# Performance work log

Hardware: AMD Instinct MI355X
Metric: run time of the kernel (lower is better)

The kernel has to match this reference:

```python
import jax, jax.numpy as jnp
from jax import lax
import numpy as np

D_MODEL = 1024
BATCH = 8
SEQ = 2048
DEPTH = 2
DEC_BATCH = 128
DEC_SEQ = 8

H_A = 6
DK_A = 64
DV_A = 64
QK_A = H_A * DK_A
W_A = H_A * DV_A
CONV_A = 4
W_B = 256
LRU_BLOCKS = 4
LRU_BLOCK = W_B // LRU_BLOCKS
CONV_B = 4
LRU_C = 8.0
H_C = 6
DK_C = 32
DV_C = 64
QK_C = H_C * DK_C
W_C = H_C * DV_C
GLA_RANK = 16
GLA_TAU = 16.0
D_MIX = W_A + W_B + W_C
CHUNK = 64
D_FF = 2816
CONV_F = 3
ALPHA = (2.0 * DEPTH) ** 0.25
BETA_INIT = (8.0 * DEPTH) ** -0.25
EPS = 1e-6

SPLIT_SIZES = (QK_A, QK_A, W_A, W_A, H_A, H_A,
               W_B, W_B,
               QK_C, QK_C, W_C, W_C, GLA_RANK)
D_IN = sum(SPLIT_SIZES)
SPLIT_POINTS = tuple(int(s) for s in np.cumsum(SPLIT_SIZES)[:-1])
CONV_A_WIDTH = 2 * QK_A + W_A


def layer_norm(x, g, b):
    xf = x.astype(jnp.float32)
    mu = xf.mean(-1, keepdims=True)
    var = jnp.square(xf - mu).mean(-1, keepdims=True)
    return ((xf - mu) * lax.rsqrt(var + EPS) * g.astype(jnp.float32) + b.astype(jnp.float32)).astype(x.dtype)


def head_rms_norm(o, g):
    return o * lax.rsqrt(jnp.mean(jnp.square(o), -1, keepdims=True) + EPS) * g.astype(jnp.float32)


def l2norm(x):
    xf = x.astype(jnp.float32)
    return xf * lax.rsqrt(jnp.sum(jnp.square(xf), -1, keepdims=True) + EPS)


def causal_dwconv(x, buf, w):
    width = w.shape[0]
    T = x.shape[1]
    xp = jnp.concatenate([buf.astype(x.dtype), x], axis=1)
    y = xp[:, 0:T] * w[0]
    for i in range(1, width):
        y = y + xp[:, i:i + T] * w[i]
    return y, xp[:, -(width - 1):]


def chunk_size(T):
    return CHUNK if T % CHUNK == 0 else T


def to_chunks(x, c):
    B, T, H, D = x.shape
    return x.reshape(B, T // c, c, H, D).transpose(1, 0, 3, 2, 4)


def from_chunks(x):
    n, B, H, c, D = x.shape
    return x.transpose(1, 0, 3, 2, 4).reshape(B, n * c, H, D)


def gated_delta_chunked(q, k, v, beta, g, s0):
    f32 = jnp.float32
    T = q.shape[1]
    dv = v.shape[-1]
    c = chunk_size(T)
    qc, kc, vc = (to_chunks(t.astype(f32), c) for t in (q, k, v))
    bc = to_chunks(beta.astype(f32)[..., None], c)[..., 0]
    gc = to_chunks(g.astype(f32)[..., None], c)[..., 0]
    incl = jnp.tril(jnp.ones((c, c), bool))
    strict = jnp.tril(jnp.ones((c, c), bool), -1)
    eye = jnp.eye(c, dtype=f32)

    def step(S, inp):
        qi, ki, vi, bi, gi = inp
        gcum = jnp.cumsum(gi, axis=-1)
        diff = gcum[..., :, None] - gcum[..., None, :]
        dec_incl = jnp.exp(jnp.where(incl, diff, -jnp.inf))
        dec_strict = jnp.where(strict, dec_incl, 0.0)
        kk = jnp.einsum('bhid,bhjd->bhij', ki, ki)
        lhs = eye + bi[..., :, None] * kk * dec_strict
        rhs = jnp.concatenate([bi[..., None] * vi, (bi * jnp.exp(gcum))[..., None] * ki], axis=-1)
        sol = lax.linalg.triangular_solve(lhs, rhs, left_side=True, lower=True, unit_diagonal=True)
        u, wk = sol[..., :dv], sol[..., dv:]
        w = u - jnp.einsum('bhik,bhkv->bhiv', wk, S)
        qk = jnp.einsum('bhid,bhjd->bhij', qi, ki) * dec_incl
        o = jnp.exp(gcum)[..., None] * jnp.einsum('bhik,bhkv->bhiv', qi, S) + jnp.einsum('bhij,bhjv->bhiv', qk, w)
        g_last = gcum[..., -1:]
        k_dec = ki * jnp.exp(g_last - gcum)[..., None]
        S_new = jnp.exp(g_last)[..., None] * S + jnp.einsum('bhjk,bhjv->bhkv', k_dec, w)
        return S_new, o

    S, o = lax.scan(step, s0.astype(f32), (qc, kc, vc, bc, gc))
    return from_chunks(o), S


def gla_chunked(q, k, v, logf, s0):
    f32 = jnp.float32
    T = q.shape[1]
    c = chunk_size(T)
    qc, kc, vc, fc = (to_chunks(t.astype(f32), c) for t in (q, k, v, logf))
    incl = jnp.tril(jnp.ones((c, c), bool))[..., None]

    def step(S, inp):
        qi, ki, vi, fi = inp
        b = jnp.cumsum(fi, axis=-2)
        diff = b[..., :, None, :] - b[..., None, :, :]
        dec = jnp.exp(jnp.where(incl, diff, -jnp.inf))
        att = jnp.einsum('bhik,bhjk,bhijk->bhij', qi, ki, dec)
        o = jnp.einsum('bhik,bhkv->bhiv', qi * jnp.exp(b), S) + jnp.einsum('bhij,bhjv->bhiv', att, vi)
        b_last = b[..., -1:, :]
        S_new = jnp.exp(b_last[..., 0, :])[..., None] * S + jnp.einsum('bhjk,bhjv->bhkv', ki * jnp.exp(b_last - b), vi)
        return S_new, o

    S, o = lax.scan(step, s0.astype(f32), (qc, kc, vc, fc))
    return from_chunks(o), S


def rg_lru(xc, h0, w_r, b_r, w_i, b_i, lam):
    f32 = jnp.float32
    B, T, _ = xc.shape
    xf = xc.astype(f32)
    xb = xf.reshape(B, T, LRU_BLOCKS, LRU_BLOCK)
    r = jax.nn.sigmoid(jnp.einsum('btnd,nde->btne', xb, w_r.astype(f32)).reshape(B, T, W_B) + b_r.astype(f32))
    i = jax.nn.sigmoid(jnp.einsum('btnd,nde->btne', xb, w_i.astype(f32)).reshape(B, T, W_B) + b_i.astype(f32))
    log_a = -LRU_C * r * jax.nn.softplus(-lam.astype(f32))
    a = jnp.exp(log_a)
    bx = jnp.sqrt(-jnp.expm1(2.0 * log_a)) * (i * xf)
    bx = bx.at[:, 0].add(a[:, 0] * h0.astype(f32))

    def combine(left, right):
        a1, b1 = left
        a2, b2 = right
        return a1 * a2, a2 * b1 + b2

    _, h = lax.associative_scan(combine, (a, bx), axis=1)
    return h, h[:, -1]


def conv_ffn(x, buf, w_up, conv_w, conv_b, w_down):
    up = x @ w_up
    gate, val = jnp.split(up, [D_FF], axis=-1)
    gate, buf_new = causal_dwconv(gate, buf, conv_w)
    h = jax.nn.gelu(gate + conv_b) * val
    return h @ w_down, buf_new


def _layer(x, st_dconv, st_delta, st_lconv, st_lru, st_gla, st_fconv,
           w_in, conv_a_w, a_log, dt_bias, norm_a_w, conv_b_w, conv_b_b,
           lru_w_r, lru_b_r, lru_w_i, lru_b_i, lru_lambda, gla_w2, gla_b2, norm_c_w,
           w_out, ln1_g, ln1_b, ffn_w_up, ffn_conv_w, ffn_conv_b, ffn_w_down, ln2_g, ln2_b):
    f32 = jnp.float32
    B, T, _ = x.shape
    proj = x @ w_in
    (qa, ka, va, za, ba, aa, xb, gb, qc, kc, vc, zc, lc) = jnp.split(proj, SPLIT_POINTS, axis=-1)

    qkv, dconv_new = causal_dwconv(jnp.concatenate([qa, ka, va], axis=-1), st_dconv, conv_a_w)
    qkv = jax.nn.silu(qkv)
    qa, ka, va = jnp.split(qkv, [QK_A, 2 * QK_A], axis=-1)
    qa = l2norm(qa.reshape(B, T, H_A, DK_A)) * DK_A ** -0.5
    ka = l2norm(ka.reshape(B, T, H_A, DK_A))
    va = va.reshape(B, T, H_A, DV_A)
    beta = jax.nn.sigmoid(ba.astype(f32))
    g = -jnp.exp(a_log.astype(f32)) * jax.nn.softplus(aa.astype(f32) + dt_bias.astype(f32))
    oa, delta_new = gated_delta_chunked(qa, ka, va, beta, g, st_delta)
    oa = head_rms_norm(oa, norm_a_w) * jax.nn.silu(za.reshape(B, T, H_A, DV_A).astype(f32))

    xb, lconv_new = causal_dwconv(xb, st_lconv, conv_b_w)
    ob, lru_new = rg_lru(xb + conv_b_b, st_lru, lru_w_r, lru_b_r, lru_w_i, lru_b_i, lru_lambda)
    ob = ob * jax.nn.gelu(gb.astype(f32))

    qc = qc.reshape(B, T, H_C, DK_C).astype(f32) * DK_C ** -0.5
    kc = kc.reshape(B, T, H_C, DK_C)
    vc = vc.reshape(B, T, H_C, DV_C)
    logf = jax.nn.log_sigmoid((lc @ gla_w2 + gla_b2).astype(f32)) / GLA_TAU
    oc, gla_new = gla_chunked(qc, kc, vc, logf.reshape(B, T, H_C, DK_C), st_gla)
    oc = head_rms_norm(oc, norm_c_w) * jax.nn.silu(zc.reshape(B, T, H_C, DV_C).astype(f32))

    heads = jnp.concatenate([oa.reshape(B, T, W_A), ob, oc.reshape(B, T, W_C)], axis=-1).astype(x.dtype)
    x = layer_norm(ALPHA * x + heads @ w_out, ln1_g, ln1_b)
    f, fconv_new = conv_ffn(x, st_fconv, ffn_w_up, ffn_conv_w, ffn_conv_b, ffn_w_down)
    x = layer_norm(ALPHA * x + f, ln2_g, ln2_b)
    return x, (dconv_new, delta_new, lconv_new, lru_new, gla_new, fconv_new)


def _trunk(x, states, weights):
    per_layer = []
    for l in range(DEPTH):
        x, st = _layer(x, *(s[l] for s in states), *(w[l] for w in weights))
        per_layer.append(st)
    stacked = tuple(jnp.stack([st[i] for st in per_layer]).astype(x.dtype) for i in range(len(states)))
    return x, stacked


def setup_inputs(seed: int = 0) -> dict:
    key = jax.random.key(seed)
    ks = iter(jax.random.split(key, 40))
    nrm = lambda shape, s: jax.random.normal(next(ks), shape, jnp.float32) * s
    L = DEPTH
    u_decay = jax.random.uniform(next(ks), (L, H_A), jnp.float32, 1.0, 16.0)
    dt = jnp.exp(jax.random.uniform(next(ks), (L, H_A), jnp.float32, np.log(1e-3), np.log(1e-1)))
    a8 = jax.random.uniform(next(ks), (L, W_B), jnp.float32, 0.9, 0.999)
    a1 = a8 ** (1.0 / LRU_C)
    return {
        'x_prompt': nrm((BATCH, SEQ, D_MODEL), 1.0),
        'x_sample': nrm((DEC_BATCH, DEC_SEQ, D_MODEL), 1.0),
        'state_delta_conv': nrm((L, DEC_BATCH, CONV_A - 1, CONV_A_WIDTH), 1.0),
        'state_delta': nrm((L, DEC_BATCH, H_A, DK_A, DV_A), 0.1),
        'state_lru_conv': nrm((L, DEC_BATCH, CONV_B - 1, W_B), 1.0),
        'state_lru': nrm((L, DEC_BATCH, W_B), 0.5),
        'state_gla': nrm((L, DEC_BATCH, H_C, DK_C, DV_C), 0.5),
        'state_ffn_conv': nrm((L, DEC_BATCH, CONV_F - 1, D_FF), 1.0),
        'w_in': nrm((L, D_MODEL, D_IN), D_MODEL ** -0.5),
        'conv_a_w': nrm((L, CONV_A, CONV_A_WIDTH), 0.5),
        'a_log': jnp.log(u_decay),
        'dt_bias': dt + jnp.log(-jnp.expm1(-dt)),
        'norm_a_w': 1.0 + nrm((L, DV_A), 0.1),
        'conv_b_w': nrm((L, CONV_B, W_B), 0.5),
        'conv_b_b': nrm((L, W_B), 0.02),
        'lru_w_r': nrm((L, LRU_BLOCKS, LRU_BLOCK, LRU_BLOCK), LRU_BLOCK ** -0.5),
        'lru_b_r': nrm((L, W_B), 0.02),
        'lru_w_i': nrm((L, LRU_BLOCKS, LRU_BLOCK, LRU_BLOCK), LRU_BLOCK ** -0.5),
        'lru_b_i': nrm((L, W_B), 0.02),
        'lru_lambda': jnp.log(a1) - jnp.log1p(-a1),
        'gla_w2': nrm((L, GLA_RANK, QK_C), GLA_RANK ** -0.5),
        'gla_b2': nrm((L, QK_C), 0.1),
        'norm_c_w': 1.0 + nrm((L, DV_C), 0.1),
        'w_out': nrm((L, D_MIX, D_MODEL), D_MIX ** -0.5 * BETA_INIT),
        'ln1_g': 1.0 + nrm((L, D_MODEL), 0.05),
        'ln1_b': nrm((L, D_MODEL), 0.02),
        'ffn_w_up': nrm((L, D_MODEL, 2 * D_FF), D_MODEL ** -0.5),
        'ffn_conv_w': nrm((L, CONV_F, D_FF), 0.5),
        'ffn_conv_b': nrm((L, D_FF), 0.02),
        'ffn_w_down': nrm((L, D_FF, D_MODEL), D_FF ** -0.5 * BETA_INIT),
        'ln2_g': 1.0 + nrm((L, D_MODEL), 0.05),
        'ln2_b': nrm((L, D_MODEL), 0.02),
    }


# ... rest of the reference not shown
```

## Files before the change

### kernel.hip

```cpp
#include <hip/hip_runtime.h>
#include <hip/hip_cooperative_groups.h>
#include <cstdio>
#include <cstdint>
namespace cg = cooperative_groups;
__device__ __forceinline__ int fresh_lane() { int x; asm volatile("v_mbcnt_lo_u32_b32 %0, -1, 0\n\tv_mbcnt_hi_u32_b32 %0, -1, %0" : "=v"(x)); return x; }
namespace pg8 {
#define PG8_LAS __attribute__((address_space(3)))
typedef unsigned short bf16_t;
typedef short bf16x8 __attribute__((ext_vector_type(8)));
typedef float f32x4 __attribute__((ext_vector_type(4)));
typedef unsigned u32x4 __attribute__((ext_vector_type(4)));
constexpr int BM = 256, BK = 64, HALF = 128, HTB = HALF * BK * 2  , STAGE_BYTES = 8 * HTB, NXCD = 8, WGM = 8;

__host__ __device__ __forceinline__ int lds_byte(int r, int c) { const int st = (r >> 4) * 2 + (c >> 5), rr = r & 15, cc = c & 31, ob = rr * 64 + cc * 2; return st * 1024 + (ob ^ (((ob >> 9) & 1) << 5)); }
__host__ __device__ __forceinline__ void stage_rc(int b, int& R, int& C) { const int st = b / 1024, sb = b % 1024, swz = sb ^ (((sb >> 9) & 1) << 5); R = (st >> 1) * 16 + swz / 64; C = (st & 1) * 32 + (swz % 64) / 2; }
__host__ __device__ __forceinline__ int perm32(int rho) { const int n = rho >> 4, i = rho & 15; return 8 * (i >> 2) + 4 * n + (i & 3); }

struct Unit { int pm, pn, k0, nt; };
struct Gemm { const bf16_t* A; const bf16_t* Bt; int M, N, K; };

struct StaticOrder {
    int nM, nN, nwg, G, c, knt;
    __host__ __device__ void init(int M, int N, int G_, int c_, int K_ = 1024) { nM = M / BM; nN = N / BM; nwg = nM * nN; G = G_; c = c_; knt = K_ / BK; }
    __host__ __device__ bool next(int i, Unit& u) const {
        const long L = (long)i * G + c; if (L >= nwg) return false;
        int wgid = (int)L; { const int q = nwg / NXCD, r = nwg % NXCD, xcd = wgid % NXCD, off = wgid / NXCD; wgid = (xcd < r ? xcd * (q + 1) : r * (q + 1) + (xcd - r) * q) + off; }
        const int nig = WGM * nN, gid = wgid / nig, fm = gid * WGM, gsz = (nM - fm) < WGM ? (nM - fm) : WGM;
        const int rem = wgid % nig; u.pm = fm + (rem & (gsz - 1)); u.pn = rem >> (31 - __builtin_clz(gsz)); u.k0 = 0; u.nt = knt; return true;
    }
    __device__ __forceinline__ void a_ready(const Unit&) const {}
    __device__ __forceinline__ void done(const Unit&) const {}
};

__device__ __forceinline__ unsigned cvt_pk_bf16(float lo, float hi) { unsigned r; asm volatile("v_cvt_pk_bf16_f32 %0, %1, %2" : "=v"(r) : "v"(lo), "v"(hi)); return r; }
struct TailOrder {
    StaticOrder so; int nsplit, G, c;
    __host__ __device__ void init(int G_, int c_, int K_) { so.init(16384, 1024, G_, c_, K_); nsplit = K_ / 256; G = G_; c = c_; }
    __host__ __device__ bool next(int i, Unit& u) const {
        const long L = (long)i * G + c;
        if (L < 256) return so.next(i, u);
        const int j = (int)L - 256; if (j >= 16 * nsplit) return false;
        const int ks = j % nsplit, uu = j / nsplit; u.pm = 64 + (uu >> 2); u.pn = uu & 3; u.k0 = ks * 256; u.nt = 4; return true;
    }
    __device__ __forceinline__ void a_ready(const Unit&) const {}
    __device__ __forceinline__ void done(const Unit&) const {}
};

typedef unsigned u32x2 __attribute__((ext_vector_type(2)));
__device__ __forceinline__ float gelu_tanh_f(float x) { const float t = 1.5957691216057308f * (x + 0.044715f * x * x * x); return x * __builtin_amdgcn_rcpf(1.0f + __expf(-t)); }

struct EpiProj {
    static constexpr bool PERM = true, AFTER_DRAIN = false;
    bf16_t* O; int ldc;
    __device__ __forceinline__ void operator()(const f32x4 (&acc)[2][2][4][2], const Unit& u, int wr, int wc, int fr, int fq) const {
        const int row0 = u.pm * BM + wr * 64 + fr, col0 = u.pn * BM + wc * 32 + 8 * fq;
#pragma unroll
        for (int ai = 0; ai < 2; ++ai)
#pragma unroll
            for (int m = 0; m < 4; ++m) { bf16_t* rowp = O + (size_t)(row0 + ai * HALF + m * 16) * ldc + col0;
#pragma unroll
                for (int bj = 0; bj < 2; ++bj) { const f32x4 v0 = acc[ai][bj][m][0], v1 = acc[ai][bj][m][1];
                    u32x4 w; w.x = cvt_pk_bf16(v0[0], v0[1]); w.y = cvt_pk_bf16(v0[2], v0[3]); w.z = cvt_pk_bf16(v1[0], v1[1]); w.w = cvt_pk_bf16(v1[2], v1[3]);
                    *(u32x4*)(rowp + bj * HALF) = w; } }
    }
};
template <bool RESB, bool OUTB> struct EpiResidT {
    static constexpr bool PERM = false, AFTER_DRAIN = false;
    const float* resP; float* out; float alpha; float* part; int nsplit; const bf16_t* resB; bf16_t* outB;
    __device__ __forceinline__ void operator()(const f32x4 (&acc)[2][2][4][2], const Unit& u, int wr, int wc, int fr, int fq) const {
        const int col0 = u.pn * BM + wc * 32 + 4 * fq;
        if (u.pm >= 64) {
            float* pt = part + (size_t)((((u.pm - 64) * 4 + u.pn) * nsplit) + (u.k0 >> 8)) * 65536;
#pragma unroll
            for (int ai = 0; ai < 2; ++ai)
#pragma unroll
                for (int m = 0; m < 4; ++m) { const unsigned ro = (unsigned)(ai * HALF + wr * 64 + m * 16 + fr) * 256u + (unsigned)(wc * 32 + 4 * fq);
#pragma unroll
                    for (int bj = 0; bj < 2; ++bj)
#pragma unroll
                        for (int n = 0; n < 2; ++n) *(f32x4*)(pt + (ro + (unsigned)(bj * HALF + n * 16))) = acc[ai][bj][m][n]; }
            return;
        }
#pragma unroll
        for (int ai = 0; ai < 2; ++ai)
#pragma unroll
            for (int m = 0; m < 4; ++m) { const unsigned ro = (unsigned)(u.pm * BM + ai * HALF + wr * 64 + m * 16 + fr) * 1024u + (unsigned)col0;
#pragma unroll
                for (int bj = 0; bj < 2; ++bj)
#pragma unroll
                    for (int n = 0; n < 2; ++n) { const unsigned o = ro + (unsigned)(bj * HALF + n * 16); f32x4 x; if constexpr (RESB) { const u32x2 rw = *(const u32x2*)(resB + o); x = (f32x4){__uint_as_float(rw.x << 16), __uint_as_float(rw.x & 0xffff0000u), __uint_as_float(rw.y << 16), __uint_as_float(rw.y & 0xffff0000u)}; } else x = *(const f32x4*)(resP + o);
                        const f32x4 y = x * alpha + acc[ai][bj][m][n];
// ... 198 lines not shown
__device__ __forceinline__ unsigned pk2(float lo, float hi) { return f2bf(lo) | (f2bf(hi) << 16); }
__device__ __forceinline__ float shidx(float v, int src) { return __int_as_float(__builtin_amdgcn_ds_bpermute(src << 2, __float_as_int(v))); }
__device__ __forceinline__ float shx(float v, int o, int lane) { return shidx(v, lane ^ o); }
__device__ __forceinline__ float wave_sum(float v, int lane) {
#pragma unroll
    for (int o = 1; o < 64; o <<= 1) v += shx(v, o, lane);
    return v;
}
__device__ __forceinline__ float sigm(float x) { return __builtin_amdgcn_rcpf(1.0f + __expf(-x)); }
__device__ __forceinline__ float siluf(float x) { return x * __builtin_amdgcn_rcpf(1.0f + __expf(-x)); }
__device__ __forceinline__ float softplusf(float x) { return x > 20.f ? x : log1pf(expf(x)); }
__device__ __forceinline__ float gelu_t(float x) { const float t = 1.5957691216057308f * (x + 0.044715f * x * x * x); return x * __builtin_amdgcn_rcpf(1.0f + __expf(-t)); }
__device__ __forceinline__ float rdlane(float v, int l) { return __int_as_float(__builtin_amdgcn_readlane(__float_as_int(v), l)); }
#define LDS_WAIT() asm volatile("s_waitcnt lgkmcnt(0)" ::: "memory")

template <int K> __device__ __forceinline__ f32x4 mma_lds(const LAS bf16* X1, int ld1, const LAS bf16* X2, int ld2, f32x4 acc, int lane) {
    const int r = lane & 15, q8 = (lane >> 4) * 8;
#pragma unroll
    for (int k0 = 0; k0 < K; k0 += 32) {
        const bf16x8 a = *(const LAS bf16x8*)(X1 + r * ld1 + k0 + q8);
        const bf16x8 b = *(const LAS bf16x8*)(X2 + r * ld2 + k0 + q8);
        acc = __builtin_amdgcn_mfma_f32_16x16x32_bf16(a, b, acc, 0, 0, 0);
    }
    return acc;
}

struct Args { const float* in[32]; float* out; unsigned char* ws; };
typedef const __attribute__((address_space(4))) Args CA;

__device__ __forceinline__ void transpose_item(const float* W, int K, int Nsrc, int mode, bf16* WT, LAS float* scr, int item, int nblk, int lane) {
    const int kb = item / nblk, nb = item % nblk, k0 = 64 * kb, n0 = 32 * nb;
    const int n = n0 + (lane & 31); int sc;
    if (mode == 0) sc = n;
    else if (mode == 1) sc = n < 1536 ? n : (n < 3216 ? n + 12 : (n < 3228 ? n - 1680 : -1));
    else { const int j = n & 255, pn = n >> 8; sc = j < 128 ? pn * 128 + j : 2816 + pn * 128 + (j - 128); }
#pragma unroll 8
    for (int i = 0; i < 32; ++i) { const int kk = 2 * i + (lane >> 5); scr[kk * 33 + (lane & 31)] = sc >= 0 ? W[(size_t)(k0 + kk) * Nsrc + sc] : 0.f; }
    LDS_WAIT();
    const int c = lane & 7;
#pragma unroll
    for (int j = 0; j < 4; ++j) { const int nn = (lane >> 3) + 8 * j; const LAS float* s = scr + (8 * c) * 33 + nn;
        v4u o; o.x = pk2(s[0 * 33], s[1 * 33]); o.y = pk2(s[2 * 33], s[3 * 33]); o.z = pk2(s[4 * 33], s[5 * 33]); o.w = pk2(s[6 * 33], s[7 * 33]);
        *(v4u*)(WT + (size_t)(n0 + nn) * K + k0 + 8 * c) = o; }
    LDS_WAIT();
}
__device__ __forceinline__ void convert_item(CA& A, LAS float* scr, int l, int it, int lane) {
    constexpr int I1 = 16 * 104, I2 = 16 * 32, I3 = 16 * 176;
    int r = it;
    if (r < I1) { transpose_item(A.in[8] + (size_t)l * D * 3228, D, 3228, 1, (bf16*)(A.ws + WS_WIN), scr, r, 104, lane); return; } r -= I1;
    if (r < I2) { transpose_item(A.in[23] + (size_t)l * D * D, D, D, 0, (bf16*)(A.ws + WS_WOUT), scr, r, 32, lane); return; } r -= I2;
    if (r < I3) { transpose_item(A.in[26] + (size_t)l * D * NUP, D, NUP, 2, (bf16*)(A.ws + WS_WUP), scr, r, 176, lane); return; } r -= I3;
    transpose_item(A.in[29] + (size_t)l * DFF * D, DFF, D, 0, (bf16*)(A.ws + WS_WDN), scr, r, 32, lane);
}
constexpr int CONV_A = 16 * 104 + 16 * 32 + 16 * 176, CONV_ALL = CONV_A + 44 * 32;
__device__ __forceinline__ void convert_weights(CA& A, LAS unsigned char* lds, int l, int first, int last, int gw, int NGW, int wave, int lane) {
    LAS float* scr = (LAS float*)(lds + wave * 16384);
    for (int it = first + gw; it < last; it += NGW) convert_item(A, scr, l, it, lane);
}
__device__ __forceinline__ void convert_weights_queue(CA& A, LAS unsigned char* lds, int l, unsigned* ctr, int wave, int lane) {
    LAS float* scr = (LAS float*)(lds + wave * 16384);
    for (;;) {
        unsigned it = 0u; if (lane == 0) it = __hip_atomic_fetch_add(ctr, 1u, __ATOMIC_RELAXED, __HIP_MEMORY_SCOPE_AGENT);
        it = (unsigned)__builtin_amdgcn_readfirstlane((int)it);
        if (it >= (unsigned)CONV_A) break;
        convert_item(A, scr, l, (int)it, lane);
    }
}
__device__ __forceinline__ void x_to_bf16(CA& A, int gw, int NGW, int lane) {
    bf16* XN = (bf16*)(A.ws + WS_XN);
    for (int m = gw; m < M; m += NGW) {
        const float* xr = m < MP ? A.in[0] + (size_t)m * D : A.in[1] + (size_t)(m - MP) * D;
        const f32x4* x4 = (const f32x4*)xr + lane; v2u* o = (v2u*)(XN + (size_t)m * D) + lane;
#pragma unroll
        for (int j = 0; j < 4; ++j) { const f32x4 v = x4[64 * j]; v2u w; w.x = pk2(v[0], v[1]); w.y = pk2(v[2], v[3]); o[64 * j] = w;
            if (m >= MP) ((f32x4*)(A.out + (size_t)m * D) + lane)[64 * j] = v * ALPHA; }
    }
}
template <int nsplit, bool INB> __device__ __forceinline__ void ln_load(CA& A, const float* part, const bf16* yb, int m, int lane, f32x4 (&v)[4]) {
    const f32x4* x4 = (const f32x4*)(A.out + (size_t)m * D) + lane;
    if (INB && m < MP) { const v2u* y2 = (const v2u*)(yb + (size_t)m * D) + lane;
#pragma unroll
        for (int j = 0; j < 4; ++j) { const v2u w = y2[64 * j]; v[j] = (f32x4){__uint_as_float(w.x << 16), __uint_as_float(w.x & 0xffff0000u), __uint_as_float(w.y << 16), __uint_as_float(w.y & 0xffff0000u)}; }
    } else {
#pragma unroll
        for (int j = 0; j < 4; ++j) v[j] = x4[64 * j]; }
    if (m >= MP) { const int pmq = (m - MP) >> 8, r = (m - MP) & 255;
#pragma unroll
        for (int j = 0; j < 4; ++j) { const float* pp = part + (size_t)((pmq * 4 + j) * nsplit) * 65536 + (size_t)r * 256 + 4 * lane;
            f32x4 pv[nsplit];
#pragma unroll
            for (int ks = 0; ks < nsplit; ++ks) pv[ks] = *(const f32x4*)(pp + (size_t)ks * 65536);
#pragma unroll
            for (int ks = 0; ks < nsplit; ++ks) v[j] = v[j] + pv[ks]; } }
}
template <bool WXN> __device__ __forceinline__ void ln_finish(CA& A, const float* g, const float* b, bool prescale, bool f32_prompt, int m, int lane, f32x4 (&v)[4]) {
    f32x4* x4 = (f32x4*)(A.out + (size_t)m * D) + lane; v2u* o = (v2u*)((bf16*)(A.ws + WS_XN) + (size_t)m * D) + lane;
    float s = 0.f;
#pragma unroll
    for (int j = 0; j < 4; ++j) s += (v[j][0] + v[j][1]) + (v[j][2] + v[j][3]);
    const float mean = wave_sum(s, lane) * (1.f / D); float s2 = 0.f;
#pragma unroll
    for (int j = 0; j < 4; ++j) { v[j] = v[j] - mean; s2 += (v[j][0] * v[j][0] + v[j][1] * v[j][1]) + (v[j][2] * v[j][2] + v[j][3] * v[j][3]); }
    const float rstd = 1.0f / sqrtf(wave_sum(s2, lane) * (1.f / D) + EPS);
#pragma unroll
    for (int j = 0; j < 4; ++j) { const f32x4 gg = *((const f32x4*)g + lane + 64 * j), bb = *((const f32x4*)b + lane + 64 * j);
        const f32x4 y = v[j] * rstd * gg + bb; if (f32_prompt || m >= MP) x4[64 * j] = (prescale && m >= MP) ? y * ALPHA : y;
        if constexpr (WXN) { v2u w; w.x = pk2(y[0], y[1]); w.y = pk2(y[2], y[3]); o[64 * j] = w; } }
// ... 120 lines not shown
        for (int o = 1; o < 64; o <<= 1) { const float t = shidx(s, (lane - o) & 63); if (lane >= o) s += t; }
        GC[lane] = s; }
#pragma unroll
    for (int sub = 0; sub < 2; ++sub) {
        LAS float* Qf = (LAS float*)(lds + sub * SUBB); LAS float* Kf = Qf + 64 * 65;
        LAS bf16* Kb = (LAS bf16*)(lds + sub * SUBB + 49920); LAS bf16* Qb = Kb + 64 * 72;
        LAS float* Gs = (LAS float*)(lds + sub * SUBB + 68352); LAS float* BETA = Gs + 64; LAS float* RQ = Gs + 192; LAS float* RK = Gs + 256;
        const long row0 = (long)b * T + (c0 + sub) * 64;
        const int i = tid >> 3, p = tid & 7; float q[8], k[8], sq = 0.f, sk = 0.f;
#pragma unroll
        for (int d = 0; d < 8; ++d) { q[d] = Qf[i * 65 + 8 * p + d]; k[d] = Kf[i * 65 + 8 * p + d]; sq += q[d] * q[d]; sk += k[d] * k[d]; }
        sq += shx(sq, 1, lane); sq += shx(sq, 2, lane); sq += shx(sq, 4, lane);
        sk += shx(sk, 1, lane); sk += shx(sk, 2, lane); sk += shx(sk, 4, lane);
        const float rq = rsqrtf(sq + EPS) * 0.125f, rk = rsqrtf(sk + EPS);
        v4u wq, wk; wq.x = pk2(q[0] * rq, q[1] * rq); wq.y = pk2(q[2] * rq, q[3] * rq); wq.z = pk2(q[4] * rq, q[5] * rq); wq.w = pk2(q[6] * rq, q[7] * rq);
        wk.x = pk2(k[0] * rk, k[1] * rk); wk.y = pk2(k[2] * rk, k[3] * rk); wk.z = pk2(k[4] * rk, k[5] * rk); wk.w = pk2(k[6] * rk, k[7] * rk);
        *(LAS v4u*)(Qb + i * 72 + 8 * p) = wq; *(LAS v4u*)(Kb + i * 72 + 8 * p) = wk;
        if (p == 0) { RQ[i] = rq; RK[i] = rk; }
    }
    __syncthreads();
    f32x4 Lt_[4];
#pragma unroll
    for (int s = 0; s < 8; ++s) {
        const int t = wave + 8 * s, sub = t >> 5, kind = (t >> 4) & 1, at = (t >> 2) & 3, bt = t & 3;
        LAS bf16* Kb = (LAS bf16*)(lds + sub * SUBB + 49920); LAS bf16* Qb = Kb + 64 * 72;
        LAS float* Gs = (LAS float*)(lds + sub * SUBB + 68352); LAS float* BETA = Gs + 64; LAS float* GC = Gs + 128;
        const int i = 16 * bt + (lane & 15), j0 = 16 * at + 4 * (lane >> 4);
        f32x4 acc = (f32x4){0.f, 0.f, 0.f, 0.f};
        if (at <= bt) acc = mma_lds<64>(Kb + at * 16 * 72, 72, (kind ? Qb : Kb) + bt * 16 * 72, 72, acc, lane);
        const float gi = GC[i];
        if (kind == 0) { const float bi = BETA[i]; f32x4 o;
#pragma unroll
            for (int e = 0; e < 4; ++e) { const int j = j0 + e; o[e] = (j < i) ? bi * acc[e] * __expf(gi - GC[j]) : 0.f; }
            Lt_[(s & 1) + 2 * (s >> 2)] = o;
        } else { float o[4];
#pragma unroll
            for (int e = 0; e < 4; ++e) { const int j = j0 + e; o[e] = (j <= i) ? acc[e] * __expf(gi - GC[j]) : 0.f; }
            v2u w; w.x = pk2(o[0], o[1]); w.y = pk2(o[2], o[3]); *(v2u*)(DT + 2 * TS + (size_t)(item0 + sub) * 4096 + i * 64 + j0) = w; }
    }
    __syncthreads();
#pragma unroll
    for (int s = 0; s < 8; ++s) {
        const int t = wave + 8 * s, sub = t >> 5, kind = (t >> 4) & 1, at = (t >> 2) & 3, bt = t & 3;
        if (kind == 0) { LAS float* Lm = (LAS float*)(lds + sub * SUBB + 49920); const int i = 16 * bt + (lane & 15), j0 = 16 * at + 4 * (lane >> 4);
            *(LAS f32x4*)(Lm + i * 68 + j0) = Lt_[(s & 1) + 2 * (s >> 2)]; }
    }
    __syncthreads();
    if (wave < 4) {
        const int sub = wave >> 1, cidx = tid & 127, item = item0 + sub;
        LAS float* Qf = (LAS float*)(lds + sub * SUBB); LAS float* Kf = Qf + 64 * 65; LAS float* Vf = Kf + 64 * 65;
        LAS float* Lm = (LAS float*)(lds + sub * SUBB + 49920);
        LAS float* Gs = (LAS float*)(lds + sub * SUBB + 68352); LAS float* BETA = Gs + 64; LAS float* GC = Gs + 128; LAS float* RK = Gs + 256;
        bf16* gWK = DT + (size_t)item * 4096; bf16* gUT = gWK + 4 * TS;
        typedef float f32x2 __attribute__((ext_vector_type(2)));
        f32x2 x2[32];
        if (cidx < 64) {
#pragma unroll
            for (int i = 0; i < 64; ++i) x2[i >> 1][i & 1] = BETA[i] * Vf[i * 65 + cidx];
        } else { const int kc = cidx - 64;
#pragma unroll
            for (int i = 0; i < 64; ++i) x2[i >> 1][i & 1] = BETA[i] * __expf(GC[i]) * RK[i] * Kf[i * 65 + kc]; }
#pragma unroll
        for (int i = 1; i < 64; ++i) { f32x2 s01 = (f32x2){0.f, 0.f}, s23 = s01;
#pragma unroll
            for (int j4 = 0; j4 < (i + 3) / 4; ++j4) { const f32x4 Lv = *(const LAS f32x4*)(Lm + i * 68 + 4 * j4);
                s01 += (f32x2){Lv[0], Lv[1]} * x2[2 * j4]; s23 += (f32x2){Lv[2], Lv[3]} * x2[2 * j4 + 1]; }
            x2[i >> 1][i & 1] -= (s01[0] + s01[1]) + (s23[0] + s23[1]); }
        if (cidx < 64) {
#pragma unroll
            for (int j8 = 0; j8 < 8; ++j8) { v4u w; w.x = pk2(x2[4 * j8][0], x2[4 * j8][1]); w.y = pk2(x2[4 * j8 + 1][0], x2[4 * j8 + 1][1]); w.z = pk2(x2[4 * j8 + 2][0], x2[4 * j8 + 2][1]); w.w = pk2(x2[4 * j8 + 3][0], x2[4 * j8 + 3][1]);
                *(v4u*)(gUT + cidx * 64 + 8 * j8) = w; }
        } else { const int kc = cidx - 64;
#pragma unroll
            for (int j = 0; j < 64; ++j) gWK[j * 64 + kc] = (bf16)f2bf(x2[j >> 1][j & 1]); }
        if (cidx == 0) ((float*)(A.ws + WS_GAM))[item] = __expf(GC[63]);
    } else {
        for (int uu_ = tid - 256; uu_ < 2048; uu_ += 256) {
            const int sub = uu_ >> 10, u2 = uu_ & 1023, item = item0 + sub;
            LAS float* Qf = (LAS float*)(lds + sub * SUBB); LAS float* Kf = Qf + 64 * 65;
            LAS float* Gs = (LAS float*)(lds + sub * SUBB + 68352); LAS float* GC = Gs + 128; LAS float* RQ = Gs + 192; LAS float* RK = Gs + 256;
            bf16* gQT = DT + TS + (size_t)item * 4096; bf16* gKDT = DT + 3 * TS + (size_t)item * 4096;
            const float gl = GC[63];
            if (u2 < 512) { const int i = u2 >> 3, k8 = (u2 & 7) * 8; const float sc = RQ[i] * __expf(GC[i]); float q[8];
#pragma unroll
                for (int d = 0; d < 8; ++d) q[d] = Qf[i * 65 + k8 + d] * sc;
                v4u w; w.x = pk2(q[0], q[1]); w.y = pk2(q[2], q[3]); w.z = pk2(q[4], q[5]); w.w = pk2(q[6], q[7]); *(v4u*)(gQT + i * 64 + k8) = w;
            } else { const int uu = u2 - 512, k = uu >> 3, j8 = (uu & 7) * 8; float q[8];
#pragma unroll
                for (int d = 0; d < 8; ++d) { const int j = j8 + d; q[d] = Kf[j * 65 + k] * RK[j] * __expf(gl - GC[j]); }
                v4u w; w.x = pk2(q[0], q[1]); w.y = pk2(q[2], q[3]); w.z = pk2(q[4], q[5]); w.w = pk2(q[6], q[7]); *(v4u*)(gKDT + k * 64 + j8) = w; }
        }
        if (c0 == 30 && tid >= 256 && tid < 448) { const int t2 = tid - 256, ten = t2 >> 6, col = ten * 384 + h * 64 + (t2 & 63); const long rl = (long)b * T + 2045;
#pragma unroll
            for (int r = 0; r < 3; ++r) A.out[O_PDCONV + (((size_t)l * 8 + b) * 3 + r) * 1152 + col] = bf2f(PROJ[(size_t)(rl + r) * NPROJ + col]); }
    }
    __syncthreads();
}

__device__ __forceinline__ void m1_gla_pair(CA& A, LAS unsigned char* lds, int l, int u, int tid, int lane, int wave) {
    constexpr int SUBB = 46080;
    const int item0 = 2 * u, bh = item0 >> 5, c0 = item0 & 31, b = bh / 6, h = bh % 6;
    const bf16* PROJ = (const bf16*)(A.ws + WS_PROJ); bf16* HEADS = (bf16*)(A.ws + WS_XN);
    const int i = tid >> 3, p = tid & 7;
    f32x4 w2v[16];
#pragma unroll
    for (int r = 0; r < 16; ++r) w2v[r] = *(const f32x4*)(A.in[20] + ((size_t)l * 16 + r) * 192 + h * 32 + 4 * p);
    const f32x4 b2v = *(const f32x4*)(A.in[21] + l * 192 + h * 32 + 4 * p);
#pragma unroll
    for (int sub = 0; sub < 2; ++sub) {
        LAS float* BC = (LAS float*)(lds + sub * SUBB + 2304);
        const size_t pr = ((size_t)b * T + (c0 + sub) * 64 + i) * NPROJ;
        float lc[16];
        const v4u l0 = *(const v4u*)(PROJ + pr + C_LC), l1 = *(const v4u*)(PROJ + pr + C_LC + 8);
        const unsigned lw[8] = {l0.x, l0.y, l0.z, l0.w, l1.x, l1.y, l1.z, l1.w};
#pragma unroll
        for (int r = 0; r < 8; ++r) { lc[2 * r] = __uint_as_float(lw[r] << 16); lc[2 * r + 1] = __uint_as_float(lw[r] & 0xffff0000u); }
#pragma unroll
        for (int d = 0; d < 4; ++d) { const int k = 4 * p + d; float lg = b2v[d];
#pragma unroll
            for (int r = 0; r < 16; ++r) lg += lc[r] * w2v[r][d];
            BC[i * 33 + k] = -softplusf(-lg) * (1.f / 16.f); }
    }
    __syncthreads();
    { const int k = tid & 31, sg = tid >> 5;
#pragma unroll
      for (int sub = 0; sub < 2; ++sub) { LAS float* BC = (LAS float*)(lds + sub * SUBB + 2304); LAS float* SEG = (LAS float*)(lds + sub * SUBB + 44032);
          SEG[sg * 32 + k] = (BC[(4 * sg) * 33 + k] + BC[(4 * sg + 1) * 33 + k]) + (BC[(4 * sg + 2) * 33 + k] + BC[(4 * sg + 3) * 33 + k]); } }
// ... 345 lines not shown
        if (old + 1u == (gen + 1u) * nloc) {
            __builtin_amdgcn_fence(__ATOMIC_RELEASE, "agent");
            asm volatile("s_waitcnt vmcnt(0)" ::: "memory");
            const unsigned og = xb_add(&bar[XB_TOP], 1u);
            const unsigned tg = og / nx;
            if (og + 1u == (tg + 1u) * nx) xb_add(&bar[XB_TOPGEN], 1u);
            else XB_SPIN(xb_ld(&bar[XB_TOPGEN]) == tg, bar);
            __builtin_amdgcn_fence(__ATOMIC_ACQUIRE, "agent");
            xb_add(&bar[XB_XGEN(b.x)], 1u);
            asm volatile("s_waitcnt vmcnt(0)" ::: "memory");
        } else {
            XB_SPIN(xb_ld(&bar[XB_XGEN(b.x)]) == gen, bar);
            __builtin_amdgcn_fence(__ATOMIC_ACQUIRE, "agent");
            asm volatile("s_waitcnt vmcnt(0)" ::: "memory");
        }
    }
    __syncthreads();
}

#define FRESHA() CA* Aq = Ap; asm volatile("" : "+s"(Aq)); CA& A = *Aq;
#define FRESH() int tid = wave * 64 + fresh_lane(); asm volatile("" : "+v"(tid)); const int lane = tid & 63; (void)lane; LAS unsigned char* lds = lds0; asm volatile("" : "+v"(lds)); (void)lds; FRESHA();
#ifndef PH
#define PH 0xffff
#endif
#ifndef REP_M1
#define REP_M1 1
#endif
#ifndef REP_M2
#define REP_M2 1
#endif
#ifndef REP_G1
#define REP_G1 1
#endif
#ifndef REP_G3
#define REP_G3 1
#endif
#define GSYNC() do { XcdBarrier xb_; xb_.bar = (unsigned*)Ap->ws + 4096; xb_.x = xb_xcc_id(); const unsigned ln_ = (unsigned)fresh_lane(); LAS unsigned char* lb_ = lds0; asm volatile("" : "+v"(lb_)); xb_.st = (volatile LAS unsigned*)(lb_ + 147392); xcd_barrier(xb_, wave == 0 && ln_ == 0u); } while (0)
template <int l> __device__ __forceinline__ void layer_body(CA* Ap, LAS unsigned char* lds0, const int wave, const int bid, const int G, const int gw, const int NGW) {
        for (int rep = 0; rep < REP_G1; ++rep) if (PH & 1) { FRESHA(); pg8::Gemm g{(const bf16*)(A.ws + WS_XN), (const bf16*)(A.ws + WS_WIN), M, NPROJ, D}; pg8::StaticOrder S; S.init(M, NPROJ, G, bid);
          pg8::EpiProj E{(bf16*)(A.ws + WS_PROJ), NPROJ};
          pg8::gemm_phase<pg8::EpiProj, pg8::StaticOrder, true, true>(lds0, g, S, E, wave); }
        GSYNC();
        for (int rep = 0; rep < REP_M1; ++rep) {
            for (int u = bid; u < 768 + 768; u += G) { FRESH(); if (u < 768) { if (PH & 8) m1_delta_pair(A, lds, l, u, tid, lane, wave); } else { if (PH & 16) m1_gla_pair(A, lds, l, u - 768, tid, lane, wave); } }
        }
        GSYNC();
        {
            for (int rep = 0; rep < REP_M2; ++rep) for (int u = bid; u < 128; u += G) { FRESH(); if (u < 48) { if (PH & 32) m2_delta(A, lds, l, u, tid, lane, wave); } else if (u < 96) { if ((PH & 64) && rep == 0) m2_gla(A, lds, l, u - 48, tid, lane, wave); } else { if (PH & 128) m2_lru(A, lds, l, u - 96, tid, lane, wave); } __syncthreads(); }
            if (PH & 2) for (int u = bid - 128; u >= 0 && u < 64; u += (G > 128 ? G - 128 : G)) { FRESH(); lru_sample_wg(A, lds, l, u, tid, lane, wave); }
            int li, ln; if (G > 128) { li = (bid - 128) * NWAVES + wave; ln = (G - 128) * NWAVES; } else { li = gw; ln = NGW; }
            if (li >= 0) {
                if (PH & 4) for (int it = li; it < 1536; it += ln) { FRESH(); if (it < 768) sample_delta_item(A, l, it, lane); else sample_gla_item(A, l, it - 768, lane); }
            }
        }
        GSYNC();
        if (PH & 256) { FRESHA(); float* XF = A.out; pg8::Gemm g{(const bf16*)(A.ws + WS_XN), (const bf16*)(A.ws + WS_WOUT), M, D, D}; pg8::TailOrder S; S.init(G, bid, D);
          pg8::EpiResidT<false, true> E{l == 0 ? A.in[0] : XF, XF, ALPHA, (float*)(A.ws + WS_PART), 4, nullptr, (pg8::bf16_t*)(A.ws + WS_YB1)};
          pg8::gemm_phase<pg8::EpiResidT<false, true>, pg8::TailOrder, true, true>(lds0, g, S, E, wave); }
        GSYNC();
        { FRESH(); ln_pass<4, true, true>(A, A.in[24] + l * D, A.in[25] + l * D, true, false, (const float*)(A.ws + WS_PART), (const bf16*)(A.ws + WS_YB1), gw, NGW, lane); }
        GSYNC();
        for (int rep = 0; rep < REP_G3; ++rep) if (PH & 512) { FRESHA(); bf16* HB = (bf16*)(A.ws + WS_H); pg8::Gemm g{(const bf16*)(A.ws + WS_XN), (const bf16*)(A.ws + WS_WUP), M, NUP, D}; pg8::StaticOrder S; S.init(M, NUP, G, bid);
          pg8::EpiFfn E{HB, (float*)(A.ws + WS_GH), (float*)(A.ws + WS_GF), A.in[27] + (size_t)l * 3 * DFF, A.in[28] + (size_t)l * DFF, A.in[7] + (size_t)l * 128 * 2 * DFF,
                        A.out + O_PFCONV + (size_t)l * 8 * 2 * DFF, A.out + O_SFCONV + (size_t)l * 128 * 2 * DFF};
          pg8::gemm_phase<pg8::EpiFfn, pg8::StaticOrder, true, true>(lds0, g, S, E, wave); }
        GSYNC();
        if (PH & 1024) { FRESH(); float* XF = A.out; bf16* HB = (bf16*)(A.ws + WS_H); pg8::Gemm g{HB, (const bf16*)(A.ws + WS_WDN), M, D, DFF}; pg8::TailOrder S; S.init(G, bid, DFF);
          { const float* GH = (const float*)(A.ws + WS_GH); const float* GF = (const float*)(A.ws + WS_GF);
            const float* cw = A.in[27] + (size_t)l * 3 * DFF; const float* cb = A.in[28] + (size_t)l * DFF;
            pg8::Unit u;
            for (int i = 0; S.next(i, u); ++i) { if (u.pm >= 64) continue;
                f32x4 w0[2], w1[2], w2[2], bb[2];
#pragma unroll
                for (int q = 0; q < 2; ++q) { const int c = 4 * (tid + 512 * q); if (c < DFF) { w0[q] = *(const f32x4*)(cw + c); w1[q] = *(const f32x4*)(cw + DFF + c); w2[q] = *(const f32x4*)(cw + 2 * DFF + c); bb[q] = *(const f32x4*)(cb + c); } }
#pragma unroll
                for (int sl = 0; sl < 4; ++sl) { const int sp = 4 * u.pm + sl; const bool first = (sp & 31) == 0;
                    f32x4 a00[2], a01[2], a10[2], a11[2], h0[2], h1[2];
#pragma unroll
                    for (int q = 0; q < 2; ++q) { const int c = 4 * (tid + 512 * q); if (c < DFF) {
                        a00[q] = *(const f32x4*)(GF + (((size_t)sp * 2 + 0) * 2 + 0) * DFF + c); a01[q] = *(const f32x4*)(GF + (((size_t)sp * 2 + 0) * 2 + 1) * DFF + c);
                        a10[q] = *(const f32x4*)(GF + (((size_t)sp * 2 + 1) * 2 + 0) * DFF + c); a11[q] = *(const f32x4*)(GF + (((size_t)sp * 2 + 1) * 2 + 1) * DFF + c);
                        if (!first) { h0[q] = *(const f32x4*)(GH + ((size_t)(sp - 1) * 2 + 0) * DFF + c); h1[q] = *(const f32x4*)(GH + ((size_t)(sp - 1) * 2 + 1) * DFF + c); }
                        else { h0[q] = (f32x4){0.f, 0.f, 0.f, 0.f}; h1[q] = h0[q]; } } }
#pragma unroll
                    for (int q = 0; q < 2; ++q) { const int c = 4 * (tid + 512 * q); if (c < DFF) {
                        const f32x4 x0 = h0[q] * w0[q] + h1[q] * w1[q] + a00[q] * w2[q] + bb[q], x1 = h1[q] * w0[q] + a00[q] * w1[q] + a10[q] * w2[q] + bb[q];
                        v2u o0, o1;
                        o0.x = pk2(pg8::gelu_tanh_f(x0[0]) * a01[q][0], pg8::gelu_tanh_f(x0[1]) * a01[q][1]); o0.y = pk2(pg8::gelu_tanh_f(x0[2]) * a01[q][2], pg8::gelu_tanh_f(x0[3]) * a01[q][3]);
                        o1.x = pk2(pg8::gelu_tanh_f(x1[0]) * a11[q][0], pg8::gelu_tanh_f(x1[1]) * a11[q][1]); o1.y = pk2(pg8::gelu_tanh_f(x1[2]) * a11[q][2], pg8::gelu_tanh_f(x1[3]) * a11[q][3]);
                        *(v2u*)(HB + (size_t)(64 * sp) * DFF + c) = o0; *(v2u*)(HB + (size_t)(64 * sp + 1) * DFF + c) = o1; } } } }
            __threadfence(); __syncthreads(); }
          pg8::EpiResidT<true, l == 0> E{XF, XF, ALPHA, (float*)(A.ws + WS_PART), 11, (const pg8::bf16_t*)(A.ws + WS_XN), (pg8::bf16_t*)(A.ws + WS_YB2)};
          pg8::gemm_phase<pg8::EpiResidT<true, l == 0>, pg8::TailOrder, true, true>(lds0, g, S, E, wave); }
        GSYNC();
        { FRESH(); ln_pass<11, l == 0, l == 0>(A, A.in[30] + l * D, A.in[31] + l * D, l == 0, true, (const float*)(A.ws + WS_PART), (const bf16*)(A.ws + WS_YB2), gw, NGW, lane); }
        if (l == 0) { FRESH(); convert_weights(A, lds, 1, 0, CONV_ALL, gw, NGW, wave, lane); }
        if (l == 0) GSYNC();
}

__global__ void __launch_bounds__(NTHR, 2) hybrid_fwd(Args Akern) {
    extern __shared__ __attribute__((aligned(16))) unsigned char lds_raw[];
    cg::grid_group grid = cg::this_grid();
    LAS unsigned char* lds0 = (LAS unsigned char*)lds_raw;
    const int tid0 = threadIdx.x, wave = __builtin_amdgcn_readfirstlane(tid0 >> 6), bid = blockIdx.x, G = gridDim.x;
    const int gw = bid * NWAVES + wave, NGW = G * NWAVES;
    CA* Ap = (CA*)__builtin_amdgcn_kernarg_segment_ptr();

    unsigned* barw = (unsigned*)Akern.ws + 4096;
    volatile LAS unsigned* bst = (volatile LAS unsigned*)(lds0 + 147392);
    if (tid0 < 2) bst[tid0] = 0u;
    (void)xcd_barrier_post(barw, bst, tid0 == 0);
    if (Akern.ws == nullptr) grid.sync();
    { FRESH(); convert_weights(A, lds, 0, 0, CONV_ALL, gw, NGW, wave, lane); }
    { FRESH(); x_to_bf16(A, gw, NGW, lane); }
    GSYNC();

    layer_body<0>(Ap, lds0, wave, bid, G, gw, NGW);
    layer_body<1>(Ap, lds0, wave, bid, G, gw, NGW);
}

extern "C" void kernel_launch(void* const* d_in, const int* in_sizes, int n_in, void* d_out, int out_size, void* d_ws, size_t ws_size, hipStream_t stream) {
    static int grid = 0;
    if (grid == 0) {
        int dev = 0, cus = 0, per_cu = 0;
        if (n_in != 32 || (size_t)out_size != O_END || ws_size < 256 * MiB) { fprintf(stderr, "kernel_launch: unexpected shapes n_in %d out %d ws %zu\n", n_in, out_size, ws_size); grid = -1; return; }
        (void)hipGetDevice(&dev); (void)hipDeviceGetAttribute(&cus, hipDeviceAttributeMultiprocessorCount, dev);
        (void)hipFuncSetAttribute((const void*)hybrid_fwd, hipFuncAttributeMaxDynamicSharedMemorySize, LDS_BYTES);
        (void)hipOccupancyMaxActiveBlocksPerMultiprocessor(&per_cu, (const void*)hybrid_fwd, NTHR, LDS_BYTES);
        (void)hipGetLastError();
        if (per_cu < 1) per_cu = 1;
        grid = cus;
    }
    if (grid < 0) return;
    if (hipMemsetAsync(d_ws, 0, 65536, stream) != hipSuccess) { fprintf(stderr, "kernel_launch: hipMemsetAsync of the control words failed\n"); return; }
    Args a{};
    for (int i = 0; i < 32; ++i) a.in[i] = (const float*)d_in[i];
    a.out = (float*)d_out; a.ws = (unsigned char*)d_ws;
    void* args[] = {&a};
    hipError_t e = hipLaunchCooperativeKernel((const void*)hybrid_fwd, dim3(grid), dim3(NTHR), args, LDS_BYTES, stream);
    if (e != hipSuccess) fprintf(stderr, "cooperative launch failed: %s (grid %d)\n", hipGetErrorString(e), grid);
}
```

Before: 2.064 ms.

## Defer non-input weight conversion into the sample-mixer phase to overlap it

Only the input-projection weight transpose now runs before the first grid sync and between layers. Conversion of the W_out, up and down weights moves into the sample delta/GLA mixer phase, run by blocks outside 96..127 when the grid is 256. This overlaps conversion with the mixer work and shortens the serial prologue and the layer-boundary tail. The change also swaps the f32x2 forward-substitution accumulators for scalar float arrays and force-inlines the tile-order helpers. The risk is that the weights must be converted before the later GEMMs that read them, which relies on the GSYNC after the mixer phase.

```diff
diff --git a/kernel.hip b/kernel.hip
--- a/kernel.hip
+++ b/kernel.hip
@@ -21,8 +21,8 @@
 
 struct StaticOrder {
     int nM, nN, nwg, G, c, knt;
-    __host__ __device__ void init(int M, int N, int G_, int c_, int K_ = 1024) { nM = M / BM; nN = N / BM; nwg = nM * nN; G = G_; c = c_; knt = K_ / BK; }
-    __host__ __device__ bool next(int i, Unit& u) const {
+    __host__ __device__ __forceinline__ void init(int M, int N, int G_, int c_, int K_ = 1024) { nM = M / BM; nN = N / BM; nwg = nM * nN; G = G_; c = c_; knt = K_ / BK; }
+    __host__ __device__ __forceinline__ bool next(int i, Unit& u) const {
         const long L = (long)i * G + c; if (L >= nwg) return false;
         int wgid = (int)L; { const int q = nwg / NXCD, r = nwg % NXCD, xcd = wgid % NXCD, off = wgid / NXCD; wgid = (xcd < r ? xcd * (q + 1) : r * (q + 1) + (xcd - r) * q) + off; }
         const int nig = WGM * nN, gid = wgid / nig, fm = gid * WGM, gsz = (nM - fm) < WGM ? (nM - fm) : WGM;
@@ -35,8 +35,8 @@
 __device__ __forceinline__ unsigned cvt_pk_bf16(float lo, float hi) { unsigned r; asm volatile("v_cvt_pk_bf16_f32 %0, %1, %2" : "=v"(r) : "v"(lo), "v"(hi)); return r; }
 struct TailOrder {
     StaticOrder so; int nsplit, G, c;
-    __host__ __device__ void init(int G_, int c_, int K_) { so.init(16384, 1024, G_, c_, K_); nsplit = K_ / 256; G = G_; c = c_; }
-    __host__ __device__ bool next(int i, Unit& u) const {
+    __host__ __device__ __forceinline__ void init(int G_, int c_, int K_) { so.init(16384, 1024, G_, c_, K_); nsplit = K_ / 256; G = G_; c = c_; }
+    __host__ __device__ __forceinline__ bool next(int i, Unit& u) const {
         const long L = (long)i * G + c;
         if (L < 256) return so.next(i, u);
         const int j = (int)L - 256; if (j >= 16 * nsplit) return false;
@@ -341,7 +341,7 @@
     if (r < I3) { transpose_item(A.in[26] + (size_t)l * D * NUP, D, NUP, 2, (bf16*)(A.ws + WS_WUP), scr, r, 176, lane); return; } r -= I3;
     transpose_item(A.in[29] + (size_t)l * DFF * D, DFF, D, 0, (bf16*)(A.ws + WS_WDN), scr, r, 32, lane);
 }
-constexpr int CONV_A = 16 * 104 + 16 * 32 + 16 * 176, CONV_ALL = CONV_A + 44 * 32;
+constexpr int CONV_IN = 16 * 104, CONV_A = 16 * 104 + 16 * 32 + 16 * 176, CONV_ALL = CONV_A + 44 * 32;
 __device__ __forceinline__ void convert_weights(CA& A, LAS unsigned char* lds, int l, int first, int last, int gw, int NGW, int wave, int lane) {
     LAS float* scr = (LAS float*)(lds + wave * 16384);
     for (int it = first + gw; it < last; it += NGW) convert_item(A, scr, l, it, lane);
@@ -568,27 +568,26 @@
         LAS float* Lm = (LAS float*)(lds + sub * SUBB + 49920);
         LAS float* Gs = (LAS float*)(lds + sub * SUBB + 68352); LAS float* BETA = Gs + 64; LAS float* GC = Gs + 128; LAS float* RK = Gs + 256;
         bf16* gWK = DT + (size_t)item * 4096; bf16* gUT = gWK + 4 * TS;
-        typedef float f32x2 __attribute__((ext_vector_type(2)));
-        f32x2 x2[32];
+        float x[64];
         if (cidx < 64) {
 #pragma unroll
-            for (int i = 0; i < 64; ++i) x2[i >> 1][i & 1] = BETA[i] * Vf[i * 65 + cidx];
+            for (int i = 0; i < 64; ++i) x[i] = BETA[i] * Vf[i * 65 + cidx];
         } else { const int kc = cidx - 64;
 #pragma unroll
-            for (int i = 0; i < 64; ++i) x2[i >> 1][i & 1] = BETA[i] * __expf(GC[i]) * RK[i] * Kf[i * 65 + kc]; }
-#pragma unroll
-        for (int i = 1; i < 64; ++i) { f32x2 s01 = (f32x2){0.f, 0.f}, s23 = s01;
+            for (int i = 0; i < 64; ++i) x[i] = BETA[i] * __expf(GC[i]) * RK[i] * Kf[i * 65 + kc]; }
+#pragma unroll
+        for (int i = 1; i < 64; ++i) { float s0 = 0.f, s1 = 0.f, s2 = 0.f, s3 = 0.f;
 #pragma unroll
             for (int j4 = 0; j4 < (i + 3) / 4; ++j4) { const f32x4 Lv = *(const LAS f32x4*)(Lm + i * 68 + 4 * j4);
-                s01 += (f32x2){Lv[0], Lv[1]} * x2[2 * j4]; s23 += (f32x2){Lv[2], Lv[3]} * x2[2 * j4 + 1]; }
-            x2[i >> 1][i & 1] -= (s01[0] + s01[1]) + (s23[0] + s23[1]); }
+                s0 += Lv[0] * x[4 * j4]; s1 += Lv[1] * x[4 * j4 + 1]; s2 += Lv[2] * x[4 * j4 + 2]; s3 += Lv[3] * x[4 * j4 + 3]; }
+            x[i] -= (s0 + s1) + (s2 + s3); }
         if (cidx < 64) {
 #pragma unroll
-            for (int j8 = 0; j8 < 8; ++j8) { v4u w; w.x = pk2(x2[4 * j8][0], x2[4 * j8][1]); w.y = pk2(x2[4 * j8 + 1][0], x2[4 * j8 + 1][1]); w.z = pk2(x2[4 * j8 + 2][0], x2[4 * j8 + 2][1]); w.w = pk2(x2[4 * j8 + 3][0], x2[4 * j8 + 3][1]);
+            for (int j8 = 0; j8 < 8; ++j8) { v4u w; w.x = pk2(x[8 * j8], x[8 * j8 + 1]); w.y = pk2(x[8 * j8 + 2], x[8 * j8 + 3]); w.z = pk2(x[8 * j8 + 4], x[8 * j8 + 5]); w.w = pk2(x[8 * j8 + 6], x[8 * j8 + 7]);
                 *(v4u*)(gUT + cidx * 64 + 8 * j8) = w; }
         } else { const int kc = cidx - 64;
 #pragma unroll
-            for (int j = 0; j < 64; ++j) gWK[j * 64 + kc] = (bf16)f2bf(x2[j >> 1][j & 1]); }
+            for (int j = 0; j < 64; ++j) gWK[j * 64 + kc] = (bf16)f2bf(x[j]); }
         if (cidx == 0) ((float*)(A.ws + WS_GAM))[item] = __expf(GC[63]);
     } else {
         for (int uu_ = tid - 256; uu_ < 2048; uu_ += 256) {
@@ -1040,6 +1039,9 @@
             if (li >= 0) {
                 if (PH & 4) for (int it = li; it < 1536; it += ln) { FRESH(); if (it < 768) sample_delta_item(A, l, it, lane); else sample_gla_item(A, l, it - 768, lane); }
             }
+            if (G == 256 ? (bid < 96 || bid >= 128) : true) { FRESH();
+                const int ci = G == 256 ? ((bid < 96 ? bid : bid - 32) * NWAVES + wave) : gw, cn = G == 256 ? 224 * NWAVES : NGW;
+                convert_weights(A, lds, l, CONV_IN, CONV_ALL, ci, cn, wave, lane); }
         }
         GSYNC();
         if (PH & 256) { FRESHA(); float* XF = A.out; pg8::Gemm g{(const bf16*)(A.ws + WS_XN), (const bf16*)(A.ws + WS_WOUT), M, D, D}; pg8::TailOrder S; S.init(G, bid, D);
@@ -1082,7 +1084,7 @@
           pg8::gemm_phase<pg8::EpiResidT<true, l == 0>, pg8::TailOrder, true, true>(lds0, g, S, E, wave); }
         GSYNC();
         { FRESH(); ln_pass<11, l == 0, l == 0>(A, A.in[30] + l * D, A.in[31] + l * D, l == 0, true, (const float*)(A.ws + WS_PART), (const bf16*)(A.ws + WS_YB2), gw, NGW, lane); }
-        if (l == 0) { FRESH(); convert_weights(A, lds, 1, 0, CONV_ALL, gw, NGW, wave, lane); }
+        if (l == 0) { FRESH(); convert_weights(A, lds, 1, 0, CONV_IN, gw, NGW, wave, lane); }
         if (l == 0) GSYNC();
 }
 
@@ -1099,7 +1101,7 @@
     if (tid0 < 2) bst[tid0] = 0u;
     (void)xcd_barrier_post(barw, bst, tid0 == 0);
     if (Akern.ws == nullptr) grid.sync();
-    { FRESH(); convert_weights(A, lds, 0, 0, CONV_ALL, gw, NGW, wave, lane); }
+    { FRESH(); convert_weights(A, lds, 0, 0, CONV_IN, gw, NGW, wave, lane); }
     { FRESH(); x_to_bf16(A, gw, NGW, lane); }
     GSYNC();
 
```

Result: no change. 2.025 ms (-1.9%).
